# Optimization experiments

Hardware: AMD Instinct MI355X
Metric: run time of the kernel (lower is better)

The kernel has to match this reference:

```python
"""One inference step (DEPTH layers) of a hybrid decoder with parallel head groups per layer.

Per layer:
  h = RMSNorm(x); z = h @ w_in (one combined projection, columns split among head groups)
  group A: sliding-window (128) grouped-query softmax attention with per-head learned sinks,
           per-head RMS QK-norm, no positional encoding, banded 128-query blocks
  group B: multi-scale retention (per-head decay gamma_h = 1 - 2^(-5-h)), rotary on q/k,
           chunkwise-recurrent form, per-head RMS norm, swish output gate
  x = x + concat(A, B) @ w_out
  x = x + relu(RMSNorm(x) @ w_up)^2 @ w_down

Inputs:
  x_prompt    (BATCH, SEQ, D_MODEL)          positions 0..SEQ-1
  x_sample    (DEC_BATCH, DEC_SEQ, D_MODEL)  positions PAST_LEN..PAST_LEN+DEC_SEQ-1
  cache_k_win (DEPTH, DEC_BATCH, W, ATT_KV_HEADS, ATT_HEAD_DIM)  last W=min(WINDOW,PAST_LEN) keys (post QK-norm)
  cache_v_win (DEPTH, DEC_BATCH, W, ATT_KV_HEADS, ATT_HEAD_DIM)  last W values
  state_ret   (DEPTH, DEC_BATCH, RET_HEADS, RET_DK, RET_DV)      retention state at position PAST_LEN-1
  weights (leading DEPTH axis).
Returns tuple:
  (y_prompt (BATCH, SEQ, D_MODEL),
   y_sample (DEC_BATCH, DEC_SEQ, D_MODEL),
   new_k_win_prompt (DEPTH, BATCH, W, ATT_KV_HEADS, ATT_HEAD_DIM),
   new_v_win_prompt (DEPTH, BATCH, W, ATT_KV_HEADS, ATT_HEAD_DIM),
   new_state_ret_prompt (DEPTH, BATCH, RET_HEADS, RET_DK, RET_DV),
   new_k_win_sample (DEPTH, DEC_BATCH, W, ATT_KV_HEADS, ATT_HEAD_DIM),
   new_v_win_sample (DEPTH, DEC_BATCH, W, ATT_KV_HEADS, ATT_HEAD_DIM),
   new_state_ret_sample (DEPTH, DEC_BATCH, RET_HEADS, RET_DK, RET_DV))
"""
import jax, jax.numpy as jnp
from jax import lax

D_MODEL = 2048
BATCH = 1
SEQ = 8192
DEPTH = 1
DEC_BATCH = 128
DEC_SEQ = 1
PAST_LEN = 8192

ATT_HEADS = 16
ATT_KV_HEADS = 2
ATT_HEAD_DIM = 64
ATT_GROUP = ATT_HEADS // ATT_KV_HEADS
WINDOW = 128
BLOCK = WINDOW
RET_HEADS = 4
RET_DK = 256
RET_DV = 256
RET_CHUNK = 128
ROPE_BASE = 10000.0
D_FF = 4 * D_MODEL
EPS = 1e-6

ATT_WIDTH = ATT_HEADS * ATT_HEAD_DIM
KV_WIDTH = ATT_KV_HEADS * ATT_HEAD_DIM
RET_QK_WIDTH = RET_HEADS * RET_DK
RET_V_WIDTH = RET_HEADS * RET_DV
MIX_WIDTH = ATT_WIDTH + RET_V_WIDTH
IN_WIDTH = ATT_WIDTH + 2 * KV_WIDTH + 2 * RET_QK_WIDTH + 2 * RET_V_WIDTH
IN_SPLITS = (ATT_WIDTH,
             ATT_WIDTH + KV_WIDTH,
             ATT_WIDTH + 2 * KV_WIDTH,
             ATT_WIDTH + 2 * KV_WIDTH + RET_QK_WIDTH,
             ATT_WIDTH + 2 * KV_WIDTH + 2 * RET_QK_WIDTH,
             ATT_WIDTH + 2 * KV_WIDTH + 2 * RET_QK_WIDTH + RET_V_WIDTH)


def _rmsnorm(x, g):
    xf = x.astype(jnp.float32)
    var = jnp.mean(jnp.square(xf), axis=-1, keepdims=True)
    return (xf * lax.rsqrt(var + EPS) * g.astype(jnp.float32)).astype(x.dtype)


def _rotary(x, pos):
    half = x.shape[-1] // 2
    inv = ROPE_BASE ** (-jnp.arange(half, dtype=jnp.float32) / half)
    ang = pos.astype(jnp.float32)[:, None] * inv[None, :]
    cos = jnp.cos(ang)[None, :, None, :]
    sin = jnp.sin(ang)[None, :, None, :]
    xf = x.astype(jnp.float32)
    x1, x2 = xf[..., :half], xf[..., half:]
    return jnp.concatenate([x1 * cos - x2 * sin, x2 * cos + x1 * sin], axis=-1).astype(x.dtype)


def _sink_softmax(s, mask, sinks):
    s = jnp.where(mask, s, -jnp.inf)
    sk = sinks.astype(jnp.float32).reshape(ATT_KV_HEADS, ATT_GROUP)[:, :, None, None]
    m = jnp.maximum(jnp.max(s, axis=-1, keepdims=True), sk)
    p = jnp.exp(s - m)
    return p / (jnp.sum(p, axis=-1, keepdims=True) + jnp.exp(sk - m))


def _swa_prompt(q, k, v, sinks):
    B, L = q.shape[:2]
    nb = L // BLOCK
    qb = q.reshape(B, nb, BLOCK, ATT_KV_HEADS, ATT_GROUP, ATT_HEAD_DIM)
    kb = k.reshape(B, nb, BLOCK, ATT_KV_HEADS, ATT_HEAD_DIM)
    vb = v.reshape(B, nb, BLOCK, ATT_KV_HEADS, ATT_HEAD_DIM)
    shift = ((0, 0), (1, 0), (0, 0), (0, 0), (0, 0))
    kk = jnp.concatenate([jnp.pad(kb[:, :-1], shift), kb], axis=2)
    vv = jnp.concatenate([jnp.pad(vb[:, :-1], shift), vb], axis=2)
    s = jnp.einsum('bnikgd,bnjkd->bnkgij', qb, kk,
                   preferred_element_type=jnp.float32) * (ATT_HEAD_DIM ** -0.5)
    blk = jnp.arange(nb)[:, None]
    qpos = blk * BLOCK + jnp.arange(BLOCK)[None, :]
    kpos = (blk - 1) * BLOCK + jnp.arange(2 * BLOCK)[None, :]
    rel = qpos[:, :, None] - kpos[:, None, :]
    mask = (rel >= 0) & (rel <= WINDOW) & (kpos[:, None, :] >= 0)
    p = _sink_softmax(s, mask[None, :, None, None], sinks)
    o = jnp.einsum('bnkgij,bnjkd->bnikgd', p.astype(v.dtype), vv)
    wb = min(WINDOW, L)
    return o.reshape(B, L, ATT_WIDTH), k[:, L - wb:], v[:, L - wb:]


def _swa_decode(q, k, v, k_buf, v_buf, sinks):
    B, T = q.shape[:2]
    W = k_buf.shape[1]
    kk = jnp.concatenate([k_buf, k], axis=1)
    vv = jnp.concatenate([v_buf, v], axis=1)
    qg = q.reshape(B, T, ATT_KV_HEADS, ATT_GROUP, ATT_HEAD_DIM)
    s = jnp.einsum('btkgd,bjkd->bkgtj', qg, kk,
                   preferred_element_type=jnp.float32) * (ATT_HEAD_DIM ** -0.5)
    qpos = PAST_LEN + jnp.arange(T)
    kpos = jnp.concatenate([PAST_LEN - W + jnp.arange(W), PAST_LEN + jnp.arange(T)])
    rel = qpos[:, None] - kpos[None, :]
    mask = (rel >= 0) & (rel <= WINDOW)
    p = _sink_softmax(s, mask[None, None, None], sinks)
    o = jnp.einsum('bkgtj,bjkd->btkgd', p.astype(v.dtype), vv)
    return o.reshape(B, T, ATT_WIDTH), kk[:, T:], vv[:, T:]


def _retention(q, k, v, s0):
    B, L = q.shape[:2]
    C = RET_CHUNK if L % RET_CHUNK == 0 else L
    n = L // C
    log_g = jnp.log1p(-jnp.exp2(-5.0 - jnp.arange(RET_HEADS, dtype=jnp.float32)))
    idx = jnp.arange(C, dtype=jnp.float32)
    rel = idx[:, None] - idx[None, :]
    dmask = jnp.where(rel[None] >= 0,
                      jnp.exp(log_g[:, None, None] * jnp.maximum(rel, 0.0)[None]), 0.0)
    qc = q.reshape(B, n, C, RET_HEADS, RET_DK)
    kc = k.reshape(B, n, C, RET_HEADS, RET_DK)
    vc = v.reshape(B, n, C, RET_HEADS, RET_DV)
    att = jnp.einsum('bnihd,bnjhd->bnhij', qc, kc) * dmask
    o_intra = jnp.einsum('bnhij,bnjhv->bnihv', att, vc)
    k_dec = kc * jnp.exp(log_g[None, :] * (C - 1.0 - idx)[:, None])[None, None, :, :, None]
    kv = jnp.einsum('bnjhd,bnjhv->bnhdv', k_dec, vc)
    chunk_decay = jnp.exp(log_g * C)[:, None, None]

    def step(s, kv_n):
        return chunk_decay * s + kv_n, s

    s_final, s_prev = lax.scan(step, s0, jnp.moveaxis(kv, 1, 0))
    s_prev = jnp.moveaxis(s_prev, 0, 1)
    q_dec = qc * jnp.exp(log_g[None, :] * (idx + 1.0)[:, None])[None, None, :, :, None]
    o_inter = jnp.einsum('bnihd,bnhdv->bnihv', q_dec, s_prev)
    return (o_intra + o_inter).reshape(B, L, RET_HEADS, RET_DV), s_final


def _layer(x, pos, k_buf, v_buf, s0, ln1_g, w_in, q_norm_g, k_norm_g, attn_sinks,
           ret_norm_g, w_out, ln2_g, w_up, w_down):
    B, L, _ = x.shape
    h = _rmsnorm(x, ln1_g)
    z = h @ w_in
    aq, ak, av, rq, rk, rv, rg = jnp.split(z, IN_SPLITS, axis=-1)
    aq = _rmsnorm(aq.reshape(B, L, ATT_HEADS, ATT_HEAD_DIM), q_norm_g)
    ak = _rmsnorm(ak.reshape(B, L, ATT_KV_HEADS, ATT_HEAD_DIM), k_norm_g)
    av = av.reshape(B, L, ATT_KV_HEADS, ATT_HEAD_DIM)
    if k_buf is None:
        a_out, k_new, v_new = _swa_prompt(aq, ak, av, attn_sinks)
    else:
        a_out, k_new, v_new = _swa_decode(aq, ak, av, k_buf, v_buf, attn_sinks)
    rq = _rotary(rq.reshape(B, L, RET_HEADS, RET_DK), pos)
    rk = _rotary(rk.reshape(B, L, RET_HEADS, RET_DK), pos)
    rv = rv.reshape(B, L, RET_HEADS, RET_DV)
    r_o, s_new = _retention(rq.astype(jnp.float32),
                            rk.astype(jnp.float32) * (RET_DK ** -0.5),
                            rv.astype(jnp.float32), s0.astype(jnp.float32))
    r_o = _rmsnorm(r_o, ret_norm_g.reshape(RET_HEADS, RET_DV)).reshape(B, L, RET_V_WIDTH)
    r_out = r_o.astype(x.dtype) * jax.nn.silu(rg)
    x = x + jnp.concatenate([a_out, r_out], axis=-1) @ w_out
    h2 = _rmsnorm(x, ln2_g)
    x = x + jnp.square(jax.nn.relu(h2 @ w_up)) @ w_down
    return x, k_new, v_new, s_new.astype(x.dtype)


def setup_inputs(seed: int = 0) -> dict:
    key = jax.random.key(seed)
    ks = jax.random.split(key, 16)
    wb = min(WINDOW, PAST_LEN)
    f32 = jnp.float32
    nrm = lambda k, shape, scale: jax.random.normal(k, shape, f32) * scale
    return {
        'x_prompt': nrm(ks[0], (BATCH, SEQ, D_MODEL), 1.0),
        'x_sample': nrm(ks[1], (DEC_BATCH, DEC_SEQ, D_MODEL), 1.0),
        'cache_k_win': nrm(ks[2], (DEPTH, DEC_BATCH, wb, ATT_KV_HEADS, ATT_HEAD_DIM), 1.0),
        'cache_v_win': nrm(ks[3], (DEPTH, DEC_BATCH, wb, ATT_KV_HEADS, ATT_HEAD_DIM), 1.0),
        'state_ret': nrm(ks[4], (DEPTH, DEC_BATCH, RET_HEADS, RET_DK, RET_DV), 0.3),
        'ln1_g': 1.0 + nrm(ks[5], (DEPTH, D_MODEL), 0.02),
        'w_in': nrm(ks[6], (DEPTH, D_MODEL, IN_WIDTH), D_MODEL ** -0.5),
        'q_norm_g': 1.0 + nrm(ks[7], (DEPTH, ATT_HEAD_DIM), 0.02),
        'k_norm_g': 1.0 + nrm(ks[8], (DEPTH, ATT_HEAD_DIM), 0.02),
        'attn_sinks': nrm(ks[9], (DEPTH, ATT_HEADS), 0.5),
        'ret_norm_g': 1.0 + nrm(ks[10], (DEPTH, RET_V_WIDTH), 0.02),
        'w_out': nrm(ks[11], (DEPTH, MIX_WIDTH, D_MODEL), MIX_WIDTH ** -0.5),
        'ln2_g': 1.0 + nrm(ks[12], (DEPTH, D_MODEL), 0.02),
        'w_up': nrm(ks[13], (DEPTH, D_MODEL, D_FF), D_MODEL ** -0.5),
        'w_down': nrm(ks[14], (DEPTH, D_FF, D_MODEL), D_FF ** -0.5),
    }


def reference(x_prompt, x_sample, cache_k_win, cache_v_win, state_ret, ln1_g, w_in, q_norm_g,
              k_norm_g, attn_sinks, ret_norm_g, w_out, ln2_g, w_up, w_down):
    pos_p = jnp.arange(x_prompt.shape[1], dtype=jnp.int32)
    pos_s = PAST_LEN + jnp.arange(x_sample.shape[1], dtype=jnp.int32)
    yp, ys = x_prompt, x_sample
    kp_l, vp_l, sp_l, ks_l, vs_l, ss_l = [], [], [], [], [], []
    s0_p = jnp.zeros((x_prompt.shape[0], RET_HEADS, RET_DK, RET_DV), jnp.float32)
    for l in range(DEPTH):
        w = (ln1_g[l], w_in[l], q_norm_g[l], k_norm_g[l], attn_sinks[l], ret_norm_g[l],
             w_out[l], ln2_g[l], w_up[l], w_down[l])
        yp, kp, vp, sp = _layer(yp, pos_p, None, None, s0_p, *w)
        ys, kn, vn, sn = _layer(ys, pos_s, cache_k_win[l], cache_v_win[l], state_ret[l], *w)
        kp_l.append(kp); vp_l.append(vp); sp_l.append(sp)
        ks_l.append(kn); vs_l.append(vn); ss_l.append(sn)
    return (yp, ys, jnp.stack(kp_l), jnp.stack(vp_l), jnp.stack(sp_l),
            jnp.stack(ks_l), jnp.stack(vs_l), jnp.stack(ss_l))
```

## Files before the change

### kernel.hip

```cpp
#include <hip/hip_runtime.h>
#include <hip/hip_cooperative_groups.h>
#include <cstdio>
#include <cstdint>
namespace cg = cooperative_groups;

#ifndef WGM_IN
#define WGM_IN 2
#endif
#ifndef WGM_OUT
#define WGM_OUT 2
#endif
#ifndef WGM_UP
#define WGM_UP 2
#endif
#ifndef WGM_DN
#define WGM_DN 2
#endif
#ifndef DUPMASK
#define DUPMASK 0
#endif
#define DI __device__ __forceinline__
#define LAS __attribute__((address_space(3)))
typedef float f32x2 __attribute__((ext_vector_type(2)));
typedef float f32x16 __attribute__((ext_vector_type(16)));
// ... 37 lines not shown
    }
    __device__ __forceinline__ void a_ready(const Unit&) const {}
    __device__ __forceinline__ void done(const Unit&) const {}
};


DI u32x4 pack8f(const f32x4& a, const f32x4& b) { u32x4 w; w.x = pk2(a[0], a[1]); w.y = pk2(a[2], a[3]); w.z = pk2(b[0], b[1]); w.w = pk2(b[2], b[3]); return w; }

struct EpiIn {
    static constexpr bool PERM = true, AFTER_DRAIN = false;
    bf16_t* Z;
    __device__ __forceinline__ void operator()(const f32x4 (&acc)[2][2][4][2], const Unit& u, int wr, int wc, int fr, int fq) const {
        const int row0 = u.pm * BM + wr * 64 + fr, col0 = u.pn * BM + wc * 32 + 8 * fq;
        if (u.pn < 5 || u.pn > 12) {
#pragma unroll
            for (int ai = 0; ai < 2; ++ai)
#pragma unroll
                for (int m = 0; m < 4; ++m) { bf16_t* rowp = Z + (size_t)(row0 + ai * HALF + m * 16) * INW + col0;
#pragma unroll
                    for (int bj = 0; bj < 2; ++bj) *(u32x4*)(rowp + bj * HALF) = pack8f(acc[ai][bj][m][0], acc[ai][bj][m][1]); }
        } else {
            const int head = (u.pn - 5) & 3; const bool isk = u.pn >= 9;
            const float lg = log1pf(-exp2f(-5.0f - (float)head));
            float inv[8];
#pragma unroll
            for (int j = 0; j < 8; ++j) inv[j] = powf(10000.0f, -(float)(wc * 32 + 8 * fq + j) * (1.0f / 128.0f));
#pragma unroll
            for (int ai = 0; ai < 2; ++ai)
#pragma unroll
                for (int m = 0; m < 4; ++m) {
                    const int row = row0 + ai * HALF + m * 16;
                    const int pos = row < LP ? row : LP; const float t = row < LP ? (float)(row & 127) : 0.0f;
                    const float f = isk ? 0.0625f * __expf(-lg * t) : __expf(lg * t);
                    f32x4 o1[2], o2[2];
#pragma unroll
                    for (int n = 0; n < 2; ++n)
#pragma unroll
                        for (int e = 0; e < 4; ++e) {
                            const float ang = (float)pos * inv[n * 4 + e];
                            double rev = (double)ang * 0.15915494309189535; rev -= floor(rev);
                            const float fr_ = (float)rev; const float sn = __builtin_amdgcn_sinf(fr_), cs = __builtin_amdgcn_cosf(fr_);
                            const float x1 = acc[ai][0][m][n][e], x2 = acc[ai][1][m][n][e];
                            o1[n][e] = (x1 * cs - x2 * sn) * f; o2[n][e] = (x2 * cs + x1 * sn) * f;
                        }
                    bf16_t* rowp = Z + (size_t)row * INW + col0;
                    *(u32x4*)(rowp) = pack8f(o1[0], o1[1]); *(u32x4*)(rowp + HALF) = pack8f(o2[0], o2[1]);
                }
        }
    }
};

struct EpiOut {
    static constexpr bool PERM = true, AFTER_DRAIN = false;
    const float* xp; const float* xs; float* X1; bf16_t* XG; const float* g2; float* part;
    __device__ __forceinline__ void operator()(const f32x4 (&acc)[2][2][4][2], const Unit& u, int wr, int wc, int fr, int fq) const {
#pragma unroll
        for (int ai = 0; ai < 2; ++ai) {
            const int rbase = u.pm * BM + ai * HALF; const bool valid = rbase < MR;
#pragma unroll
            for (int m = 0; m < 4; ++m) {
                const int row = rbase + wr * 64 + m * 16 + fr;
                const float* xrow = row < LP ? xp + (size_t)row * DM : xs + (size_t)(row - LP) * DM;
                float ss = 0.f;
#pragma unroll
                for (int bj = 0; bj < 2; ++bj) {
                    const int col = u.pn * BM + bj * HALF + wc * 32 + 8 * fq;
                    f32x4 v0 = {0.f, 0.f, 0.f, 0.f}, v1 = {0.f, 0.f, 0.f, 0.f};
                    if (valid) { v0 = acc[ai][bj][m][0] + *(const f32x4*)(xrow + col); v1 = acc[ai][bj][m][1] + *(const f32x4*)(xrow + col + 4);
                        *(f32x4*)(X1 + (size_t)row * DM + col) = v0; *(f32x4*)(X1 + (size_t)row * DM + col + 4) = v1; }
                    ss += (v0[0] * v0[0] + v0[1] * v0[1]) + (v0[2] * v0[2] + v0[3] * v0[3]) + (v1[0] * v1[0] + v1[1] * v1[1]) + (v1[2] * v1[2] + v1[3] * v1[3]);
                    const f32x4 ga = *(const f32x4*)(g2 + col), gb = *(const f32x4*)(g2 + col + 4);
                    *(u32x4*)(XG + (size_t)row * DM + col) = pack8f(v0 * ga, v1 * gb);
                }
                ss += __shfl_xor(ss, 16); ss += __shfl_xor(ss, 32);
                if (fq == 0) part[(size_t)row * 32 + u.pn * 4 + wc] = ss;
            }
        }
    }
};

struct EpiUp {
    static constexpr bool PERM = true, AFTER_DRAIN = false;
    bf16_t* U;
    __device__ __forceinline__ void operator()(const f32x4 (&acc)[2][2][4][2], const Unit& u, int wr, int wc, int fr, int fq) const {
        const int row0 = u.pm * BM + wr * 64 + fr, col0 = u.pn * BM + wc * 32 + 8 * fq;
#pragma unroll
        for (int ai = 0; ai < 2; ++ai)
#pragma unroll
            for (int m = 0; m < 4; ++m) { bf16_t* rowp = U + (size_t)(row0 + ai * HALF + m * 16) * FF + col0;
#pragma unroll
                for (int bj = 0; bj < 2; ++bj) { f32x4 a = acc[ai][bj][m][0], b = acc[ai][bj][m][1];
#pragma unroll
                    for (int e = 0; e < 4; ++e) { a[e] = fmaxf(a[e], 0.f); a[e] *= a[e]; b[e] = fmaxf(b[e], 0.f); b[e] *= b[e]; }
                    *(u32x4*)(rowp + bj * HALF) = pack8f(a, b); } }
    }
};

struct EpiDown {
    static constexpr bool PERM = true, AFTER_DRAIN = false;
    float* Y; const float* rstd2;
    __device__ __forceinline__ void operator()(const f32x4 (&acc)[2][2][4][2], const Unit& u, int wr, int wc, int fr, int fq) const {
#pragma unroll
        for (int ai = 0; ai < 2; ++ai) {
            const int rbase = u.pm * BM + ai * HALF; if (rbase >= MR) continue;
#pragma unroll
            for (int m = 0; m < 4; ++m) {
                const int row = rbase + wr * 64 + m * 16 + fr; const float r2 = rstd2[row];
#pragma unroll
                for (int bj = 0; bj < 2; ++bj) { float* p = Y + (size_t)row * DM + u.pn * BM + bj * HALF + wc * 32 + 8 * fq;
                    const f32x4 a = *(const f32x4*)p, b = *(const f32x4*)(p + 4);
                    *(f32x4*)p = a + acc[ai][bj][m][0] * r2; *(f32x4*)(p + 4) = b + acc[ai][bj][m][1] * r2; }
            }
        }
    }
};
template <class Epi, class Sched, bool ALIGN_EPI = false, bool SP2 = false>
__device__ __forceinline__ void gemm_phase(PG8_LAS unsigned char* lds, const Gemm g, const Sched& S, const Epi& E) {
    const int tid = threadIdx.x, wid = __builtin_amdgcn_readfirstlane(tid >> 6), lane = tid & 63, wr = wid >> 2, wc = wid & 3, fr = lane & 15, fq = lane >> 4;
    const int K = g.K, nt = K / BK;
    unsigned voffA[2], voffB[2];
#pragma unroll
    for (int i = 0; i < 2; ++i) { int R, C; stage_rc(tid * 16 + i * 8192, R, C); const int Rb = Epi::PERM ? ((R & ~31) + perm32(R & 31)) : R;
        voffA[i] = (unsigned)(R * K + C) * 2u; voffB[i] = (unsigned)(Rb * K + C) * 2u; }
    const size_t kstep = (size_t)(BK * 2);
    const size_t hstep = (size_t)HALF * K * 2;
    const size_t tstep = 2 * hstep;
    const unsigned ldsw = (unsigned)wid * 1024u;
    const int aoff = lds_byte(wr * 64 + fr, fq * 8), boff = lds_byte(wc * 32 + fr, fq * 8);
#define PG8_SA(b, h) (((b) * 2 + (h)) * HTB)
#define PG8_SB(b, h) ((4 + (b) * 2 + (h)) * HTB)
#define PG8_STAGE(bufoff, gbase, voff) do { _Pragma("unroll") for (int _i = 0; _i < 2; ++_i) \
        __builtin_amdgcn_global_load_lds((const unsigned*)((const char*)(gbase) + (voff)[_i]), (PG8_LAS unsigned*)(lds + (bufoff) + ldsw + _i * 8192), 16, 0, 0); } while (0)
#define PG8_LDA(dst, b, h) do { _Pragma("unroll") for (int m = 0; m < 4; ++m) _Pragma("unroll") for (int k = 0; k < 2; ++k) dst[m][k] = *(const PG8_LAS bf16x8*)(lds + PG8_SA(b, h) + aoff + m * 2048 + k * 1024); } while (0)
#define PG8_LDB(dst, b, h) do { _Pragma("unroll") for (int n = 0; n < 2; ++n) _Pragma("unroll") for (int k = 0; k < 2; ++k) dst[n][k] = *(const PG8_LAS bf16x8*)(lds + PG8_SB(b, h) + boff + n * 2048 + k * 1024); } while (0)
#define PG8_MMA(ai, bj, At, Bt) do { __builtin_amdgcn_s_setprio(1); _Pragma("unroll") for (int m = 0; m < 4; ++m) _Pragma("unroll") for (int n = 0; n < 2; ++n) _Pragma("unroll") for (int k = 0; k < 2; ++k) \
        acc[ai][bj][m][n] = __builtin_amdgcn_mfma_f32_16x16x32_bf16(Bt[n][k], At[m][k], acc[ai][bj][m][n], 0, 0, 0); __builtin_amdgcn_s_setprio(0); } while (0)
#define PG8_WAIT_V(n) asm volatile("s_waitcnt vmcnt(" #n ")" ::: "memory")
#define PG8_WAIT_L(n) asm volatile("s_waitcnt lgkmcnt(" #n ")" ::: "memory")
#define PG8_BAR __builtin_amdgcn_s_barrier()
#define PG8_SCHED __builtin_amdgcn_sched_barrier(0)
    Unit cur, nxt; int ui = 0;
    if (!S.next(0, cur)) return;
    f32x4 acc[2][2][4][2];
#pragma unroll
    for (int a = 0; a < 2; ++a)
#pragma unroll
        for (int b = 0; b < 2; ++b)
#pragma unroll
            for (int m = 0; m < 4; ++m)
#pragma unroll
                for (int n = 0; n < 2; ++n) acc[a][b][m][n] = (f32x4){0.f, 0.f, 0.f, 0.f};
    bf16x8 At[4][2], B0[2][2], B1[2][2];
    const char* cA = (const char*)g.A + (size_t)cur.pm * tstep; const char* cB = (const char*)g.Bt + (size_t)cur.pn * tstep;
    S.a_ready(cur);
    if constexpr (SP2) {
        PG8_STAGE(PG8_SB(0, 0), cB, voffB); PG8_STAGE(PG8_SB(0, 1), cB + hstep, voffB); PG8_STAGE(PG8_SA(0, 0), cA, voffA); PG8_STAGE(PG8_SA(0, 1), cA + hstep, voffA);
        if (wr == 1) PG8_BAR;
        PG8_WAIT_V(2); PG8_BAR;
        PG8_STAGE(PG8_SB(1, 0), cB + kstep, voffB); PG8_STAGE(PG8_SA(1, 0), cA + kstep, voffA); PG8_STAGE(PG8_SB(1, 1), cB + hstep + kstep, voffB);
        PG8_WAIT_V(6); PG8_BAR;
    } else {
        PG8_STAGE(PG8_SB(0, 0), cB, voffB); PG8_STAGE(PG8_SA(0, 0), cA, voffA); PG8_STAGE(PG8_SB(0, 1), cB + hstep, voffB); PG8_STAGE(PG8_SA(0, 1), cA + hstep, voffA);
        if (wr == 1) PG8_BAR;
        PG8_WAIT_V(4); PG8_BAR;
        PG8_STAGE(PG8_SB(1, 0), cB + kstep, voffB); PG8_STAGE(PG8_SA(1, 0), cA + kstep, voffA); PG8_STAGE(PG8_SB(1, 1), cB + hstep + kstep, voffB);
        PG8_WAIT_V(6); PG8_BAR;
// ... 56 lines not shown
#undef PG8_SA
#undef PG8_SB
#undef PG8_STAGE
#undef PG8_LDA
#undef PG8_LDB
#undef PG8_MMA
#undef PG8_WAIT_V
#undef PG8_WAIT_L
#undef PG8_BAR
#undef PG8_SCHED
}
}

using pg8::bf16_t; using pg8::bf16x8; using pg8::f32x4; using pg8::u32x4;
#define MFMA32(a, b, c) __builtin_amdgcn_mfma_f32_32x32x16_bf16((a), (b), (c), 0, 0, 0)
DI int crow(int reg, int h) { return (reg & 3) + 8 * (reg >> 2) + 4 * h; }
DI float wave_sum(float v) {
#pragma unroll
    for (int o = 1; o < 64; o <<= 1) v += __shfl_xor(v, o);
    return v;
}
DI float wave_max(float v) {
#pragma unroll
    for (int o = 1; o < 64; o <<= 1) v = fmaxf(v, __shfl_xor(v, o));
    return v;
}
DI bf16x8 pack8(const f32x16& x, int s) { u32x4 p; p.x = pk2(x[8 * s], x[8 * s + 1]); p.y = pk2(x[8 * s + 2], x[8 * s + 3]); p.z = pk2(x[8 * s + 4], x[8 * s + 5]); p.w = pk2(x[8 * s + 6], x[8 * s + 7]); return __builtin_bit_cast(bf16x8, p); }
DI bf16x8 cat4(s16x4 lo, s16x4 hi) { return __builtin_shufflevector(lo, hi, 0, 1, 2, 3, 4, 5, 6, 7); }
DI f32x16 zero16() { f32x16 z;
#pragma unroll
    for (int i = 0; i < 16; ++i) z[i] = 0.f;
    return z; }
DI float gamma_of(int h) { return 1.0f - exp2f(-5.0f - (float)h); }

constexpr size_t MiB = 1u << 20;
constexpr size_t WS_WIN = 1 * MiB;
constexpr size_t WS_WOUT = 23 * MiB;
constexpr size_t WS_WUP = 31 * MiB;
constexpr size_t WS_WDN = 63 * MiB;
constexpr size_t WS_H1 = 95 * MiB;
constexpr size_t WS_MIX = 128 * MiB;
constexpr size_t WS_PART = 161 * MiB;
constexpr size_t WS_RSTD2 = 163 * MiB;
constexpr size_t WS_Z = 164 * MiB;
constexpr size_t WS_KV = 252 * MiB;
constexpr size_t WS_SP = 316 * MiB;
constexpr size_t WS_U = 164 * MiB;
constexpr size_t WS_END = 348 * MiB;
static_assert(WS_Z + (size_t)MP * INW * 2 <= WS_KV && WS_U + (size_t)MP * FF * 2 <= WS_END && WS_H1 + (size_t)MP * DM * 2 <= WS_MIX && WS_MIX + (size_t)MP * DM * 2 <= WS_PART, "ws map");
constexpr int LDS_BYTES = 147456;

constexpr size_t O_Y = 0, O_KP = (size_t)MR * DM, O_VP = O_KP + 16384, O_SP = O_VP + 16384, O_KS = O_SP + 262144, O_VS = O_KS + 2097152, O_SS = O_VS + 2097152, O_END = O_SS + 33554432;

struct TItem { const float* W; bf16_t* WT; int K, N, item; };
DI void p0_load(const TItem& t, f32x4 (&v)[8], int lane) {
    const int nblk = t.N / 32, kb = t.item / nblk, nb = t.item % nblk, k0 = 64 * kb, n0 = 32 * nb, c = lane & 7, rr = lane >> 3;
#pragma unroll
    for (int i = 0; i < 8; ++i) v[i] = __builtin_nontemporal_load((const f32x4*)(t.W + (size_t)(k0 + 8 * i + rr) * t.N + n0 + 4 * c));
}
DI void p0_store(const TItem& t, const f32x4 (&v)[8], LAS float* scr, int lane) {
    const int nblk = t.N / 32, kb = t.item / nblk, nb = t.item % nblk, k0 = 64 * kb, n0 = 32 * nb, c = lane & 7, rr = lane >> 3;
#pragma unroll
    for (int i = 0; i < 8; ++i) { LAS float* d = scr + (8 * i + rr) * 33 + 4 * c; d[0] = v[i][0]; d[1] = v[i][1]; d[2] = v[i][2]; d[3] = v[i][3]; }
    asm volatile("s_waitcnt lgkmcnt(0)" ::: "memory");
#pragma unroll
    for (int j = 0; j < 4; ++j) { const int n = (lane >> 3) + 8 * j; const LAS float* s = scr + (8 * c) * 33 + n;
        u32x4 o; o.x = pk2(s[0 * 33], s[1 * 33]); o.y = pk2(s[2 * 33], s[3 * 33]); o.z = pk2(s[4 * 33], s[5 * 33]); o.w = pk2(s[6 * 33], s[7 * 33]);
        *(u32x4*)(t.WT + (size_t)(n0 + n) * t.K + k0 + 8 * c) = o; }
    asm volatile("s_waitcnt lgkmcnt(0)" ::: "memory");
}
struct ResIn { const float* w; bf16_t* wt; DI TItem operator()(int it) const { return TItem{w, wt, DM, INW, it}; } };
struct ResRest { const float* w_out; const float* w_up; const float* w_dn; bf16_t* WOUT; bf16_t* WUP; bf16_t* WDN;
    DI TItem operator()(int it) const { constexpr int I_OUT = (DM / 64) * (DM / 32), I_UP = (DM / 64) * (FF / 32); int r = it;
        if (r < I_OUT) return TItem{w_out, WOUT, DM, DM, r}; r -= I_OUT;
        if (r < I_UP) return TItem{w_up, WUP, DM, FF, r}; r -= I_UP;
        return TItem{w_dn, WDN, FF, DM, r}; } };
template <class Resolve>
DI void p0_convert(const Resolve R, int first, int stride, int total, LAS float* scr, int lane) {
    for (int it = first; it < total; it += 2 * stride) {
        const bool two = it + stride < total;
        const TItem t0 = R(it), t1 = R(two ? it + stride : it);
        f32x4 v0[8], v1[8];
        p0_load(t0, v0, lane);
        if (two) p0_load(t1, v1, lane);
        p0_store(t0, v0, scr, lane);
        if (two) p0_store(t1, v1, scr + 64 * 33, lane);
    }
}
DI void rms_row(const float* xrow, const float* g, bf16_t* orow, int lane) {
    f32x4 v[8]; float s = 0.f;
#pragma unroll
    for (int j = 0; j < 8; ++j) { v[j] = *((const f32x4*)xrow + lane + 64 * j); s += (v[j][0] * v[j][0] + v[j][1] * v[j][1]) + (v[j][2] * v[j][2] + v[j][3] * v[j][3]); }
    const float rstd = rsqrtf(wave_sum(s) * (1.0f / DM) + EPS);
#pragma unroll
    for (int j = 0; j < 8; ++j) { const f32x4 gg = *((const f32x4*)g + lane + 64 * j); u32x2 o; o.x = pk2(v[j][0] * rstd * gg[0], v[j][1] * rstd * gg[1]); o.y = pk2(v[j][2] * rstd * gg[2], v[j][3] * rstd * gg[3]);
        *((u32x2*)orow + lane + 64 * j) = o; }
}

DI void stage_T128x256(LAS unsigned char* img, const bf16_t* src, int tid) {
#pragma unroll
    for (int k = 0; k < 4; ++k) {
        const int it = k * 512 + tid, dgl = it & 3, tpl = (it >> 2) & 15, rest = it >> 6, dg = dgl + 4 * (rest & 7), tp = tpl + 16 * (rest >> 3);
        const bf16_t* p = src + (size_t)(2 * tp) * INW + dg * 8;
        const u32x4 a = *(const u32x4*)p, b = *(const u32x4*)(p + INW);
#pragma unroll
        for (int e = 0; e < 8; ++e) {
            const unsigned lo = (e & 1) ? (a[e >> 1] >> 16) : (a[e >> 1] & 0xffffu), hi = (e & 1) ? (b[e >> 1] & 0xffff0000u) : (b[e >> 1] << 16);
            *(LAS unsigned*)(img + (dg * 8 + e) * 264 + tp * 4) = lo | hi;
        }
    }
}

DI void ret_step1(LAS unsigned char* lds, const bf16_t* Z, bf16_t* KV, int n, int h, int tid) {
    LAS unsigned char* Kt = lds; LAS unsigned char* Vt = lds + 256 * 264;
    const int lane = tid & 63, wid = tid >> 6, r = lane & 31, hh = lane >> 5;
    stage_T128x256(Kt, Z + (size_t)(n * 128) * INW + C_RK + h * 256, tid);
    stage_T128x256(Vt, Z + (size_t)(n * 128) * INW + C_RV + h * 256, tid);
    __syncthreads();
    f32x16 acc[8];
#pragma unroll
    for (int i = 0; i < 8; ++i) acc[i] = zero16();
    const int dk0 = wid * 32;
#pragma unroll 2
    for (int s = 0; s < 8; ++s) {
        const LAS unsigned char* pa = Kt + (dk0 + r) * 264 + (16 * s + 8 * hh) * 2;
        const bf16x8 A = cat4(*(const LAS s16x4*)pa, *(const LAS s16x4*)(pa + 8));
#pragma unroll
        for (int dt = 0; dt < 8; ++dt) {
            const LAS unsigned char* pb = Vt + (dt * 32 + r) * 264 + (16 * s + 8 * hh) * 2;
// ... 274 lines not shown
#pragma unroll 8
    for (int d = 0; d < 64; ++d) { const float q = qs[wid * 64 + d]; s1 += q * Kc[lane * 65 + d]; s2 += q * Kc[(lane + 64) * 65 + d]; }
    const float s3 = wave_sum(qs[wid * 64 + lane] * Kc[128 * 65 + lane]);
    const float sink = sinks[hq];
    const float m = fmaxf(wave_max(fmaxf(s1, s2)), fmaxf(s3, sink));
    const float p1 = __expf(s1 - m), p2 = __expf(s2 - m), p3 = __expf(s3 - m);
    const float denom = wave_sum(p1 + p2) + p3 + __expf(sink - m);
    pw[wid * 132 + lane] = p1; pw[wid * 132 + 64 + lane] = p2; if (lane == 0) pw[wid * 132 + 128] = p3;
    __syncthreads();
    float o = 0.f;
#pragma unroll 3
    for (int j = 0; j < 129; ++j) o += pw[wid * 132 + j] * Vc[j * 64 + lane];
    MIX[(size_t)(LP + b) * DM + hq * 64 + lane] = (bf16_t)(pk2(o / denom, 0.f) & 0xffffu);
    __syncthreads();
}

template <class Epi>
DI void skinny_unit(LAS unsigned char* lds, const bf16_t* A, const bf16_t* Wt, int K, int cgi, int k0, const Epi& E, int tid) {
    const int lane = tid & 63, wid = tid >> 6, r = lane & 31, hh = lane >> 5;
    const int c0 = cgi * 32;
    const bf16_t* pa = A + (size_t)r * K + k0 + wid * 256 + 8 * hh;
    const bf16_t* pb = Wt + (size_t)(c0 + r) * K + k0 + wid * 256 + 8 * hh;
    const size_t rs = (size_t)32 * K;
    f32x16 acc[4];
#pragma unroll
    for (int i = 0; i < 4; ++i) acc[i] = zero16();
    bf16x8 fb[3][2], fa[3][2][4];
#define SK_LOAD(buf, c) do { _Pragma("unroll") for (int s = 0; s < 2; ++s) { fb[buf][s] = *(const bf16x8*)(pb + 32 * (c) + 16 * s); \
        _Pragma("unroll") for (int mt = 0; mt < 4; ++mt) fa[buf][s][mt] = *(const bf16x8*)(pa + mt * rs + 32 * (c) + 16 * s); } } while (0)
#define SK_MMA(buf) do { _Pragma("unroll") for (int s = 0; s < 2; ++s) _Pragma("unroll") for (int mt = 0; mt < 4; ++mt) acc[mt] = MFMA32(fa[buf][s][mt], fb[buf][s], acc[mt]); } while (0)
    SK_LOAD(0, 0); SK_LOAD(1, 1);
    SK_LOAD(2, 2); SK_MMA(0);
    SK_LOAD(0, 3); SK_MMA(1);
    SK_LOAD(1, 4); SK_MMA(2);
    SK_LOAD(2, 5); SK_MMA(0);
    SK_LOAD(0, 6); SK_MMA(1);
    SK_LOAD(1, 7); SK_MMA(2);
    SK_MMA(0); SK_MMA(1);
#undef SK_LOAD
#undef SK_MMA
    LAS float* red = (LAS float*)lds;
#pragma unroll
    for (int mt = 0; mt < 4; ++mt)
#pragma unroll
        for (int i = 0; i < 16; ++i) red[(wid * 128 + mt * 32 + crow(i, hh)) * 32 + r] = acc[mt][i];
    __syncthreads();
    const int row = tid >> 2, c8 = (tid & 3) * 8;
    f32x4 sa = {0.f, 0.f, 0.f, 0.f}, sb = {0.f, 0.f, 0.f, 0.f};
#pragma unroll
    for (int w = 0; w < 8; ++w) { sa += *(const LAS f32x4*)(red + (w * 128 + row) * 32 + c8); sb += *(const LAS f32x4*)(red + (w * 128 + row) * 32 + c8 + 4); }
    E(row, c0 + c8, sa); E(row, c0 + c8 + 4, sb);
    __syncthreads();
}
struct SkOut { const float* xs; float* X1s; bf16_t* XGs; const float* g2;
    DI void operator()(int row, int col, f32x4 a) const { const f32x4 v = a + *(const f32x4*)(xs + (size_t)row * DM + col); *(f32x4*)(X1s + (size_t)row * DM + col) = v;
        const f32x4 g = *(const f32x4*)(g2 + col); u32x2 o; o.x = pk2(v[0] * g[0], v[1] * g[1]); o.y = pk2(v[2] * g[2], v[3] * g[3]); *(u32x2*)(XGs + (size_t)row * DM + col) = o; } };
struct SkUp { bf16_t* Us;
    DI void operator()(int row, int col, f32x4 a) const {
#pragma unroll
        for (int e = 0; e < 4; ++e) { a[e] = fmaxf(a[e], 0.f); a[e] *= a[e]; }
        u32x2 o; o.x = pk2(a[0], a[1]); o.y = pk2(a[2], a[3]); *(u32x2*)(Us + (size_t)row * FF + col) = o; } };
struct SkSlab { float* slab;
    DI void operator()(int row, int col, f32x4 a) const { *(f32x4*)(slab + (size_t)row * DM + col) = a; } };

#define RLX_AGENT __ATOMIC_RELAXED, __HIP_MEMORY_SCOPE_AGENT
#define XB_TMO      128
#define XB_XCNT(j)  (256  + 64 * (j))
#define XB_XSUB(j)  (1280 + 64 * (j))
#define XB_XGEN(j)  (2304 + 64 * (j))
#define XB_TOP      3328
#define XB_TOPGEN   3392
#define XCD_BAR_WORDS 3456
#define XB_SPIN_CAP (1u << 18)

__device__ __forceinline__ unsigned xb_ld(unsigned* p)              { return __hip_atomic_load(p, __ATOMIC_RELAXED, __HIP_MEMORY_SCOPE_AGENT); }
__device__ __forceinline__ unsigned xb_add(unsigned* p, unsigned v) { return __hip_atomic_fetch_add(p, v, __ATOMIC_RELAXED, __HIP_MEMORY_SCOPE_AGENT); }
__device__ __forceinline__ unsigned xb_xcc_id() { return (unsigned)__builtin_amdgcn_s_getreg((3 << 11) | 20) & 0xFu; }
#define XB_SPIN(cond, bar) do { unsigned _sp = 0; while (cond) { __builtin_amdgcn_s_sleep(1); \
    if ((++_sp & 255u) == 0u) { if (xb_ld(&(bar)[XB_TMO])) break; if (_sp > XB_SPIN_CAP) { atomicAdd(&(bar)[XB_TMO], 1u); break; } } } } while (0)

struct XcdBarrier {
    unsigned* bar; unsigned x;
    volatile LAS unsigned* st;
};

__device__ __forceinline__ XcdBarrier xcd_barrier_post(unsigned* bar, volatile LAS unsigned* st) {
    XcdBarrier b; b.bar = bar; b.x = xb_xcc_id(); b.st = st;
    if (threadIdx.x == 0) (void)xb_add(&bar[XB_XCNT(b.x)], 1u);
    return b;
}
__device__ __forceinline__ void xcd_barrier_complete(unsigned* bar, unsigned x, unsigned& nloc, unsigned& nx) {
    const unsigned G = gridDim.x * gridDim.y * gridDim.z;
    unsigned sum, cnt, mine, sp = 0u;
    for (;;) {
        sum = 0u; cnt = 0u; mine = 0u;
#pragma unroll
        for (unsigned j = 0; j < 16; ++j) { const unsigned c = xb_ld(&bar[XB_XCNT(j)]); sum += c; cnt += (c > 0u) ? 1u : 0u; mine = (j == x) ? c : mine; }
        if (sum == G) break;
        __builtin_amdgcn_s_sleep(1);
        if ((++sp & 255u) == 0u) { if (xb_ld(&bar[XB_TMO])) break; if (sp > XB_SPIN_CAP) { atomicAdd(&bar[XB_TMO], 1u); break; } }
    }
    nloc = mine > 0u ? mine : 1u; nx = cnt > 0u ? cnt : 1u;
}

__device__ __forceinline__ void xcd_barrier(const XcdBarrier& b) {
    asm volatile("s_waitcnt vmcnt(0)" ::: "memory");
    __syncthreads();
    if (threadIdx.x == 0) {
        unsigned* bar = b.bar;
// ... 2 lines not shown
        if (nloc == 0u) { xcd_barrier_complete(bar, b.x, nloc, nx); b.st[0] = nloc; b.st[1] = nx; }
        const unsigned old = xb_add(&bar[XB_XSUB(b.x)], 1u);
        const unsigned gen = old / nloc;
        if (old + 1u == (gen + 1u) * nloc) {
            __builtin_amdgcn_fence(__ATOMIC_RELEASE, "agent");
            asm volatile("s_waitcnt vmcnt(0)" ::: "memory");
            const unsigned og = xb_add(&bar[XB_TOP], 1u);
            const unsigned tg = og / nx;
            if (og + 1u == (tg + 1u) * nx) xb_add(&bar[XB_TOPGEN], 1u);
            else XB_SPIN(xb_ld(&bar[XB_TOPGEN]) == tg, bar);
            __builtin_amdgcn_fence(__ATOMIC_ACQUIRE, "agent");
            xb_add(&bar[XB_XGEN(b.x)], 1u);
            asm volatile("s_waitcnt vmcnt(0)" ::: "memory");
        } else {
            XB_SPIN(xb_ld(&bar[XB_XGEN(b.x)]) == gen, bar);
            __builtin_amdgcn_fence(__ATOMIC_ACQUIRE, "agent");
            asm volatile("s_waitcnt vmcnt(0)" ::: "memory");
        }
    }
    __syncthreads();
}

struct Args { const float* in[15]; float* out; unsigned char* ws; int ph_lo, ph_hi; };
constexpr int NPH = 9;
constexpr int NP0_REST = 7424;

__global__ void __launch_bounds__(512, 2) fwd_kernel(Args a) {
    extern __shared__ __attribute__((aligned(16))) unsigned char lds_raw[];
    LAS unsigned char* lds = (LAS unsigned char*)lds_raw;
    cg::grid_group grid = cg::this_grid();
    const int tid = threadIdx.x, lane = tid & 63, wid = __builtin_amdgcn_readfirstlane(tid >> 6);
    const int G = gridDim.x, bx = blockIdx.x;
    unsigned char* ws = a.ws; float* out = a.out;
    const float* x_p = a.in[0]; const float* x_s = a.in[1]; const float* cache_k = a.in[2]; const float* cache_v = a.in[3]; const float* state0 = a.in[4];
    const float* ln1_g = a.in[5]; const float* w_in = a.in[6]; const float* gq = a.in[7]; const float* gk = a.in[8]; const float* sinks = a.in[9];
    const float* rng = a.in[10]; const float* w_out = a.in[11]; const float* ln2_g = a.in[12]; const float* w_up = a.in[13]; const float* w_dn = a.in[14];
    bf16_t* WIN = (bf16_t*)(ws + WS_WIN); bf16_t* WOUT = (bf16_t*)(ws + WS_WOUT); bf16_t* WUP = (bf16_t*)(ws + WS_WUP); bf16_t* WDN = (bf16_t*)(ws + WS_WDN);
    bf16_t* H1 = (bf16_t*)(ws + WS_H1); bf16_t* XG = H1; bf16_t* MIX = (bf16_t*)(ws + WS_MIX); bf16_t* Z = (bf16_t*)(ws + WS_Z); bf16_t* U = (bf16_t*)(ws + WS_U);
    float* PART = (float*)(ws + WS_PART); float* RSTD2 = (float*)(ws + WS_RSTD2); bf16_t* KV = (bf16_t*)(ws + WS_KV); bf16_t* SP = (bf16_t*)(ws + WS_SP); float* SLAB = (float*)(ws + WS_SP);
    const int lo = a.ph_lo, hi = a.ph_hi;
#define IN(k) (lo <= (k) && (k) < hi)
    volatile LAS unsigned* MISC = (volatile LAS unsigned*)(lds + LDS_BYTES - 64);
    if (tid < 16) MISC[tid] = 0u;
    __syncthreads();
    const XcdBarrier bar = xcd_barrier_post((unsigned*)ws + 1024, MISC + 8);
    if (lo > hi) grid.sync();
#define SEAM(k) do { if (IN(k) && IN((k) + 1)) xcd_barrier(bar); } while (0)

    if (IN(0)) for (int rep_ = 0; rep_ < 1 + ((DUPMASK >> 0) & 1); ++rep_) { if (rep_) xcd_barrier(bar);
        LAS float* scr = (LAS float*)(lds + wid * 17408);
        const int gw = bx * 8 + wid, NGW = G * 8;
        constexpr int I_IN = (DM / 64) * (INW / 32);
        p0_convert(ResIn{w_in, WIN}, gw, NGW, I_IN, scr, lane);
        p0_convert(ResRest{w_out, w_up, w_dn, WOUT, WUP, WDN}, gw, NGW, NP0_REST, scr, lane);
        for (int m = gw; m < MP; m += NGW) {
            if (m < MR) rms_row(m < LP ? x_p + (size_t)m * DM : x_s + (size_t)(m - LP) * DM, ln1_g, H1 + (size_t)m * DM, lane);
            else {
#pragma unroll
                for (int j = 0; j < 8; ++j) *((u32x2*)(H1 + (size_t)m * DM) + lane + 64 * j) = (u32x2){0u, 0u};
            }
        }
    }
    SEAM(0);
    if (IN(1)) for (int rep_ = 0; rep_ < 1 + ((DUPMASK >> 1) & 1); ++rep_) { if (rep_) xcd_barrier(bar);
        pg8::Gemm g{H1, WIN, MP, INW, DM}; pg8::StaticOrder S; S.init(MP, INW, G, bx, WGM_IN);
        pg8::EpiIn E{Z};
        pg8::gemm_phase<pg8::EpiIn, pg8::StaticOrder, true, true>(lds, g, S, E);
        {
            constexpr int NT = (MP / 256) * (INW / 256); const int rounds = (NT + G - 1) / G, first_idle = NT - (rounds - 1) * G;
            const int nidle = (first_idle < G) ? (G - first_idle) : G, me = (first_idle < G) ? (bx - first_idle) : bx;
            if (me >= 0) {
                LAS float* scr = (LAS float*)(lds + wid * 17408);
                constexpr int I_OUT = (DM / 64) * (DM / 32), I_UP = (DM / 64) * (FF / 32), I_DN = (FF / 64) * (DM / 32);
                p0_convert(ResRest{w_out, w_up, w_dn, WOUT, WUP, WDN}, NP0_REST + me * 8 + wid, nidle * 8, I_OUT + I_UP + I_DN, scr, lane);
            }
        }
    }
    SEAM(1);
    if (IN(2)) for (int rep_ = 0; rep_ < 1 + ((DUPMASK >> 2) & 1); ++rep_) { if (rep_) xcd_barrier(bar);
        if (bx & 1) for (int u = bx; u < 256; u += G) ret_decode_unit(lds, Z, state0, out + O_SS, MIX, rng, u >> 2, u & 3, tid);
        for (int u = bx; u < 256; u += G) ret_step1(lds, Z, KV, u >> 2, u & 3, tid);
        if (!(bx & 1)) for (int u = bx; u < 256; u += G) ret_decode_unit(lds, Z, state0, out + O_SS, MIX, rng, u >> 2, u & 3, tid);
    }
    SEAM(2);
    if (IN(3)) for (int rep_ = 0; rep_ < 1 + ((DUPMASK >> 3) & 1); ++rep_) { if (rep_) xcd_barrier(bar);
        if (tid < 256) ret_scan(KV, SP, out + O_SP, bx * 256 + tid, G * 256);
        if (bx & 1) for (int u = bx; u < 256; u += G) attn_decode_unit(lds, Z, cache_k, cache_v, MIX, gq, gk, sinks, out + O_KS, out + O_VS, u >> 1, u & 1, tid);
        for (int u = 256 + bx; u < 512; u += G) ret_decode_unit(lds, Z, state0, out + O_SS, MIX, rng, u >> 2, u & 3, tid);
        if (!(bx & 1)) for (int u = bx; u < 256; u += G) attn_decode_unit(lds, Z, cache_k, cache_v, MIX, gq, gk, sinks, out + O_KS, out + O_VS, u >> 1, u & 1, tid);
    }
    SEAM(3);
    if (IN(4)) for (int rep_ = 0; rep_ < 1 + ((DUPMASK >> 4) & 1); ++rep_) { if (rep_) xcd_barrier(bar);
        for (int u = bx; u < 256; u += G) ret_step2(lds, Z, SP, MIX, rng, u >> 2, u & 3, tid);
        for (int u = bx; u < 256; u += G) attn_prompt_unit(lds, Z, MIX, gq, gk, sinks, out + O_KP, out + O_VP, u >> 2, (u >> 1) & 1, u & 1, tid);
    }
    SEAM(4);
    if (IN(5)) for (int rep_ = 0; rep_ < 1 + ((DUPMASK >> 5) & 1); ++rep_) { if (rep_) xcd_barrier(bar);
        pg8::Gemm g{MIX, WOUT, LP, DM, DM}; pg8::StaticOrder S; S.init(LP, DM, G, bx, WGM_OUT);
        pg8::EpiOut E{x_p, x_s, out + O_Y, XG, ln2_g, PART};
        pg8::gemm_phase<pg8::EpiOut, pg8::StaticOrder, true, true>(lds, g, S, E);
        const SkOut SE{x_s, out + O_Y + (size_t)LP * DM, XG + (size_t)LP * DM, ln2_g};
        for (int u = G - 1 - bx; u < DM / 32; u += G) skinny_unit(lds, MIX + (size_t)LP * DM, WOUT, DM, u, 0, SE, tid);
    }
    SEAM(5);
    if (IN(6)) for (int rep_ = 0; rep_ < 1 + ((DUPMASK >> 6) & 1); ++rep_) { if (rep_) xcd_barrier(bar);
        for (int row = bx + G * tid; row < LP; row += G * 512) { float s = 0.f;
#pragma unroll
            for (int j = 0; j < 8; ++j) { const f32x4 p = *(const f32x4*)(PART + (size_t)row * 32 + 4 * j); s += (p[0] + p[1]) + (p[2] + p[3]); }
            RSTD2[row] = 1.0f / (s * (1.0f / DM) + EPS); }
        for (int row = LP + bx * 8 + wid; row < MR; row += G * 8) {
            const float* xr = out + O_Y + (size_t)row * DM; float s = 0.f;
#pragma unroll
            for (int j = 0; j < 8; ++j) { const f32x4 v = *((const f32x4*)xr + lane + 64 * j); s += (v[0] * v[0] + v[1] * v[1]) + (v[2] * v[2] + v[3] * v[3]); }
            s = wave_sum(s); if (lane == 0) RSTD2[row] = 1.0f / (s * (1.0f / DM) + EPS); }
        pg8::Gemm g{XG, WUP, LP, FF, DM}; pg8::StaticOrder S; S.init(LP, FF, G, bx, WGM_UP);
        pg8::EpiUp E{U};
        pg8::gemm_phase<pg8::EpiUp, pg8::StaticOrder, true, true>(lds, g, S, E);
        const SkUp SE{U + (size_t)LP * FF};
        for (int u = bx; u < FF / 32; u += G) skinny_unit(lds, XG + (size_t)LP * DM, WUP, DM, u, 0, SE, tid);
    }
    SEAM(6);
    if (IN(7)) {
        pg8::Gemm g{U, WDN, LP, DM, FF}; pg8::StaticOrder S; S.init(LP, DM, G, bx, WGM_DN);
        pg8::EpiDown E{out + O_Y, RSTD2};
        pg8::gemm_phase<pg8::EpiDown, pg8::StaticOrder, true, true>(lds, g, S, E);
        for (int u = bx; u < 4 * (DM / 32); u += G) { const SkSlab SE{SLAB + (size_t)(u & 3) * NS * DM}; skinny_unit(lds, U + (size_t)LP * FF, WDN, FF, u >> 2, (u & 3) * 2048, SE, tid); }
    }
    SEAM(7);
    if (IN(8)) {
        for (int e = bx * 512 + tid; e < NS * DM / 4; e += G * 512) {
            const int row = e >> 9; float* p = out + O_Y + (size_t)LP * DM + (size_t)e * 4;
            const f32x4 s = (*(const f32x4*)(SLAB + (size_t)e * 4) + *(const f32x4*)(SLAB + (size_t)NS * DM + (size_t)e * 4)) + (*(const f32x4*)(SLAB + (size_t)2 * NS * DM + (size_t)e * 4) + *(const f32x4*)(SLAB + (size_t)3 * NS * DM + (size_t)e * 4));
            *(f32x4*)p = *(const f32x4*)p + s * RSTD2[LP + row];
        }
    }
#undef IN
#undef SEAM
}

#ifndef N_LAUNCHES
#define N_LAUNCHES 1
#endif
extern "C" void kernel_launch(void* const* d_in, const int* in_sizes, int n_in, void* d_out, int out_size, void* d_ws, size_t ws_size, hipStream_t stream) {
    static int grid = 0;
    if (grid == 0) {
        if (n_in != 15 || (size_t)out_size != O_END || ws_size < WS_END) { fprintf(stderr, "kernel_launch: unexpected shapes (n_in %d out %d ws %zu)\n", n_in, out_size, ws_size); grid = -1; return; }
        int dev = 0, cus = 0, per_cu = 0;
        (void)hipGetDevice(&dev); (void)hipDeviceGetAttribute(&cus, hipDeviceAttributeMultiprocessorCount, dev);
        if (hipFuncSetAttribute((const void*)fwd_kernel, hipFuncAttributeMaxDynamicSharedMemorySize, LDS_BYTES) != hipSuccess) { fprintf(stderr, "kernel_launch: hipFuncSetAttribute failed\n"); grid = -1; return; }
        (void)hipOccupancyMaxActiveBlocksPerMultiprocessor(&per_cu, (const void*)fwd_kernel, 512, LDS_BYTES);
        (void)hipGetLastError();
        if (per_cu < 1) { fprintf(stderr, "kernel_launch: occupancy query says %d blocks per CU\n", per_cu); }
        grid = cus > 0 ? cus : 256;
    }
    if (grid < 0) return;
    if (hipMemsetAsync(d_ws, 0, 65536, stream) != hipSuccess) { fprintf(stderr, "kernel_launch: memset failed\n"); return; }
    Args a{};
    for (int i = 0; i < 15; ++i) a.in[i] = (const float*)d_in[i];
    a.out = (float*)d_out; a.ws = (unsigned char*)d_ws;
    if (N_LAUNCHES == 1) {
        a.ph_lo = 0; a.ph_hi = NPH;
        void* args[] = {&a};
        hipError_t e = hipLaunchCooperativeKernel((const void*)fwd_kernel, dim3(grid), dim3(512), args, LDS_BYTES, stream);
        if (e != hipSuccess) fprintf(stderr, "cooperative launch failed: %s (grid %d)\n", hipGetErrorString(e), grid);
    } else {
        for (int p = 0; p < NPH; ++p) { a.ph_lo = p; a.ph_hi = p + 1; hipLaunchKernelGGL(fwd_kernel, dim3(grid), dim3(512), LDS_BYTES, stream, a); }
    }
}
```

Before: 958.0 us.

## Fold ln2 gain into w_up and keep post-attention residual in bf16

The RMSNorm gain for the FFN is now folded into the w_up weights during the one-time weight conversion, so the out-projection epilogue writes the raw residual sum once as bf16 instead of writing both an fp32 residual copy and a gain-scaled bf16 copy. The down-projection epilogue then rebuilds the residual from that bf16 buffer rather than reading back the fp32 one. This cuts epilogue memory traffic for the prompt rows. In exchange, the residual stream for prompt rows is rounded to bf16 before the final add, which loses precision, and the row-validity guards in both epilogues are removed.

```diff
diff --git a/kernel.hip b/kernel.hip
--- a/kernel.hip
+++ b/kernel.hip
@@ -113,30 +113,25 @@
 
 struct EpiOut {
     static constexpr bool PERM = true, AFTER_DRAIN = false;
-    const float* xp; const float* xs; float* X1; bf16_t* XG; const float* g2; float* part;
+    const float* xp; bf16_t* X1B; float* part;
     __device__ __forceinline__ void operator()(const f32x4 (&acc)[2][2][4][2], const Unit& u, int wr, int wc, int fr, int fq) const {
 #pragma unroll
-        for (int ai = 0; ai < 2; ++ai) {
-            const int rbase = u.pm * BM + ai * HALF; const bool valid = rbase < MR;
+        for (int ai = 0; ai < 2; ++ai)
 #pragma unroll
             for (int m = 0; m < 4; ++m) {
-                const int row = rbase + wr * 64 + m * 16 + fr;
-                const float* xrow = row < LP ? xp + (size_t)row * DM : xs + (size_t)(row - LP) * DM;
+                const int row = u.pm * BM + ai * HALF + wr * 64 + m * 16 + fr;
+                const float* xrow = xp + (size_t)row * DM;
                 float ss = 0.f;
 #pragma unroll
                 for (int bj = 0; bj < 2; ++bj) {
                     const int col = u.pn * BM + bj * HALF + wc * 32 + 8 * fq;
-                    f32x4 v0 = {0.f, 0.f, 0.f, 0.f}, v1 = {0.f, 0.f, 0.f, 0.f};
-                    if (valid) { v0 = acc[ai][bj][m][0] + *(const f32x4*)(xrow + col); v1 = acc[ai][bj][m][1] + *(const f32x4*)(xrow + col + 4);
-                        *(f32x4*)(X1 + (size_t)row * DM + col) = v0; *(f32x4*)(X1 + (size_t)row * DM + col + 4) = v1; }
+                    const f32x4 v0 = acc[ai][bj][m][0] + *(const f32x4*)(xrow + col), v1 = acc[ai][bj][m][1] + *(const f32x4*)(xrow + col + 4);
                     ss += (v0[0] * v0[0] + v0[1] * v0[1]) + (v0[2] * v0[2] + v0[3] * v0[3]) + (v1[0] * v1[0] + v1[1] * v1[1]) + (v1[2] * v1[2] + v1[3] * v1[3]);
-                    const f32x4 ga = *(const f32x4*)(g2 + col), gb = *(const f32x4*)(g2 + col + 4);
-                    *(u32x4*)(XG + (size_t)row * DM + col) = pack8f(v0 * ga, v1 * gb);
+                    *(u32x4*)(X1B + (size_t)row * DM + col) = pack8f(v0, v1);
                 }
                 ss += __shfl_xor(ss, 16); ss += __shfl_xor(ss, 32);
                 if (fq == 0) part[(size_t)row * 32 + u.pn * 4 + wc] = ss;
             }
-        }
     }
 };
 
@@ -159,20 +154,19 @@
 
 struct EpiDown {
     static constexpr bool PERM = true, AFTER_DRAIN = false;
-    float* Y; const float* rstd2;
+    float* Y; const bf16_t* X1B; const float* rstd2;
     __device__ __forceinline__ void operator()(const f32x4 (&acc)[2][2][4][2], const Unit& u, int wr, int wc, int fr, int fq) const {
 #pragma unroll
-        for (int ai = 0; ai < 2; ++ai) {
-            const int rbase = u.pm * BM + ai * HALF; if (rbase >= MR) continue;
+        for (int ai = 0; ai < 2; ++ai)
 #pragma unroll
             for (int m = 0; m < 4; ++m) {
-                const int row = rbase + wr * 64 + m * 16 + fr; const float r2 = rstd2[row];
-#pragma unroll
-                for (int bj = 0; bj < 2; ++bj) { float* p = Y + (size_t)row * DM + u.pn * BM + bj * HALF + wc * 32 + 8 * fq;
-                    const f32x4 a = *(const f32x4*)p, b = *(const f32x4*)(p + 4);
-                    *(f32x4*)p = a + acc[ai][bj][m][0] * r2; *(f32x4*)(p + 4) = b + acc[ai][bj][m][1] * r2; }
+                const int row = u.pm * BM + ai * HALF + wr * 64 + m * 16 + fr; const float r2 = rstd2[row];
+#pragma unroll
+                for (int bj = 0; bj < 2; ++bj) { const size_t o = (size_t)row * DM + u.pn * BM + bj * HALF + wc * 32 + 8 * fq;
+                    const u32x4 xb = *(const u32x4*)(X1B + o);
+                    const f32x4 a = {bflo(xb.x), bfhi(xb.x), bflo(xb.y), bfhi(xb.y)}, b = {bflo(xb.z), bfhi(xb.z), bflo(xb.w), bfhi(xb.w)};
+                    *(f32x4*)(Y + o) = a + acc[ai][bj][m][0] * r2; *(f32x4*)(Y + o + 4) = b + acc[ai][bj][m][1] * r2; }
             }
-        }
     }
 };
 template <class Epi, class Sched, bool ALIGN_EPI = false, bool SP2 = false>
@@ -335,11 +329,15 @@
 
 constexpr size_t O_Y = 0, O_KP = (size_t)MR * DM, O_VP = O_KP + 16384, O_SP = O_VP + 16384, O_KS = O_SP + 262144, O_VS = O_KS + 2097152, O_SS = O_VS + 2097152, O_END = O_SS + 33554432;
 
-struct TItem { const float* W; bf16_t* WT; int K, N, item; };
+struct TItem { const float* W; bf16_t* WT; int K, N, item; const float* rs; };
 DI void p0_load(const TItem& t, f32x4 (&v)[8], int lane) {
     const int nblk = t.N / 32, kb = t.item / nblk, nb = t.item % nblk, k0 = 64 * kb, n0 = 32 * nb, c = lane & 7, rr = lane >> 3;
 #pragma unroll
     for (int i = 0; i < 8; ++i) v[i] = __builtin_nontemporal_load((const f32x4*)(t.W + (size_t)(k0 + 8 * i + rr) * t.N + n0 + 4 * c));
+    if (t.rs) {
+#pragma unroll
+        for (int i = 0; i < 8; ++i) v[i] = v[i] * t.rs[k0 + 8 * i + rr];
+    }
 }
 DI void p0_store(const TItem& t, const f32x4 (&v)[8], LAS float* scr, int lane) {
     const int nblk = t.N / 32, kb = t.item / nblk, nb = t.item % nblk, k0 = 64 * kb, n0 = 32 * nb, c = lane & 7, rr = lane >> 3;
@@ -352,12 +350,12 @@
         *(u32x4*)(t.WT + (size_t)(n0 + n) * t.K + k0 + 8 * c) = o; }
     asm volatile("s_waitcnt lgkmcnt(0)" ::: "memory");
 }
-struct ResIn { const float* w; bf16_t* wt; DI TItem operator()(int it) const { return TItem{w, wt, DM, INW, it}; } };
-struct ResRest { const float* w_out; const float* w_up; const float* w_dn; bf16_t* WOUT; bf16_t* WUP; bf16_t* WDN;
+struct ResIn { const float* w; bf16_t* wt; DI TItem operator()(int it) const { return TItem{w, wt, DM, INW, it, nullptr}; } };
+struct ResRest { const float* w_out; const float* w_up; const float* w_dn; bf16_t* WOUT; bf16_t* WUP; bf16_t* WDN; const float* g2;
     DI TItem operator()(int it) const { constexpr int I_OUT = (DM / 64) * (DM / 32), I_UP = (DM / 64) * (FF / 32); int r = it;
-        if (r < I_OUT) return TItem{w_out, WOUT, DM, DM, r}; r -= I_OUT;
-        if (r < I_UP) return TItem{w_up, WUP, DM, FF, r}; r -= I_UP;
-        return TItem{w_dn, WDN, FF, DM, r}; } };
+        if (r < I_OUT) return TItem{w_out, WOUT, DM, DM, r, nullptr}; r -= I_OUT;
+        if (r < I_UP) return TItem{w_up, WUP, DM, FF, r, g2}; r -= I_UP;
+        return TItem{w_dn, WDN, FF, DM, r, nullptr}; } };
 template <class Resolve>
 DI void p0_convert(const Resolve R, int first, int stride, int total, LAS float* scr, int lane) {
     for (int it = first; it < total; it += 2 * stride) {
@@ -738,9 +736,9 @@
     E(row, c0 + c8, sa); E(row, c0 + c8 + 4, sb);
     __syncthreads();
 }
-struct SkOut { const float* xs; float* X1s; bf16_t* XGs; const float* g2;
+struct SkOut { const float* xs; float* X1s; bf16_t* XBs;
     DI void operator()(int row, int col, f32x4 a) const { const f32x4 v = a + *(const f32x4*)(xs + (size_t)row * DM + col); *(f32x4*)(X1s + (size_t)row * DM + col) = v;
-        const f32x4 g = *(const f32x4*)(g2 + col); u32x2 o; o.x = pk2(v[0] * g[0], v[1] * g[1]); o.y = pk2(v[2] * g[2], v[3] * g[3]); *(u32x2*)(XGs + (size_t)row * DM + col) = o; } };
+        u32x2 o; o.x = pk2(v[0], v[1]); o.y = pk2(v[2], v[3]); *(u32x2*)(XBs + (size_t)row * DM + col) = o; } };
 struct SkUp { bf16_t* Us;
     DI void operator()(int row, int col, f32x4 a) const {
 #pragma unroll
@@ -849,7 +847,7 @@
         const int gw = bx * 8 + wid, NGW = G * 8;
         constexpr int I_IN = (DM / 64) * (INW / 32);
         p0_convert(ResIn{w_in, WIN}, gw, NGW, I_IN, scr, lane);
-        p0_convert(ResRest{w_out, w_up, w_dn, WOUT, WUP, WDN}, gw, NGW, NP0_REST, scr, lane);
+        p0_convert(ResRest{w_out, w_up, w_dn, WOUT, WUP, WDN, ln2_g}, gw, NGW, NP0_REST, scr, lane);
         for (int m = gw; m < MP; m += NGW) {
             if (m < MR) rms_row(m < LP ? x_p + (size_t)m * DM : x_s + (size_t)(m - LP) * DM, ln1_g, H1 + (size_t)m * DM, lane);
             else {
@@ -869,7 +867,7 @@
             if (me >= 0) {
                 LAS float* scr = (LAS float*)(lds + wid * 17408);
                 constexpr int I_OUT = (DM / 64) * (DM / 32), I_UP = (DM / 64) * (FF / 32), I_DN = (FF / 64) * (DM / 32);
-                p0_convert(ResRest{w_out, w_up, w_dn, WOUT, WUP, WDN}, NP0_REST + me * 8 + wid, nidle * 8, I_OUT + I_UP + I_DN, scr, lane);
+                p0_convert(ResRest{w_out, w_up, w_dn, WOUT, WUP, WDN, ln2_g}, NP0_REST + me * 8 + wid, nidle * 8, I_OUT + I_UP + I_DN, scr, lane);
             }
         }
     }
@@ -894,9 +892,9 @@
     SEAM(4);
     if (IN(5)) for (int rep_ = 0; rep_ < 1 + ((DUPMASK >> 5) & 1); ++rep_) { if (rep_) xcd_barrier(bar);
         pg8::Gemm g{MIX, WOUT, LP, DM, DM}; pg8::StaticOrder S; S.init(LP, DM, G, bx, WGM_OUT);
-        pg8::EpiOut E{x_p, x_s, out + O_Y, XG, ln2_g, PART};
+        pg8::EpiOut E{x_p, XG, PART};
         pg8::gemm_phase<pg8::EpiOut, pg8::StaticOrder, true, true>(lds, g, S, E);
-        const SkOut SE{x_s, out + O_Y + (size_t)LP * DM, XG + (size_t)LP * DM, ln2_g};
+        const SkOut SE{x_s, out + O_Y + (size_t)LP * DM, XG + (size_t)LP * DM};
         for (int u = G - 1 - bx; u < DM / 32; u += G) skinny_unit(lds, MIX + (size_t)LP * DM, WOUT, DM, u, 0, SE, tid);
     }
     SEAM(5);
@@ -919,7 +917,7 @@
     SEAM(6);
     if (IN(7)) {
         pg8::Gemm g{U, WDN, LP, DM, FF}; pg8::StaticOrder S; S.init(LP, DM, G, bx, WGM_DN);
-        pg8::EpiDown E{out + O_Y, RSTD2};
+        pg8::EpiDown E{out + O_Y, XG, RSTD2};
         pg8::gemm_phase<pg8::EpiDown, pg8::StaticOrder, true, true>(lds, g, S, E);
         for (int u = bx; u < 4 * (DM / 32); u += G) { const SkSlab SE{SLAB + (size_t)(u & 3) * NS * DM}; skinny_unit(lds, U + (size_t)LP * FF, WDN, FF, u >> 2, (u & 3) * 2048, SE, tid); }
     }
```

After: 946.4 us. No clear change (-1.2%).
